# Kernel tuning notes

Hardware: AMD Instinct MI355X
Metric: run time of the kernel (lower is better)

Reference implementation:

```python
"""Hybrid bidirectional encoder block (Hymba-style parallel head groups).

One layer = three sandwich-normed sub-layers on the residual stream:
  1. hybrid token mixer: one combined input projection whose columns are split
     between (A) banded sliding-window GQA with rotary and a learned per-head
     sink logit (window +-128) and (B) bidirectional multi-scale retention
     (RetNet chunkwise form, one scan per direction, separate learned decays),
     per-group output norms, concatenation, one output projection;
  2. cross-attention (4 heads) into 256 memory tokens;
  3. dense SwiGLU FFN.
Inputs: x (BATCH, SEQ, D_MODEL), mem (BATCH, 256, D_MODEL), per-layer params
stacked on a leading DEPTH axis. Output: (BATCH, SEQ, D_MODEL).
"""
import jax, jax.numpy as jnp
from jax import lax

D_MODEL = 1024
BATCH = 4
SEQ = 8192
DEPTH = 1

N_MEM = 256
ATTN_HEADS = 8
ATTN_KV_HEADS = 2
ATTN_HEAD_DIM = 64
ATTN_WIDTH = ATTN_HEADS * ATTN_HEAD_DIM
ATTN_KV_WIDTH = ATTN_KV_HEADS * ATTN_HEAD_DIM
WINDOW = 128
BLOCK = 128
RET_HEADS = 4
RET_HEAD_DIM = 128
RET_WIDTH = RET_HEADS * RET_HEAD_DIM
RET_CHUNK = 128
MIX_WIDTH = ATTN_WIDTH + RET_WIDTH
IN_COLS = ATTN_WIDTH + 2 * ATTN_KV_WIDTH + 4 * RET_WIDTH
XA_HEADS = 4
XA_HEAD_DIM = D_MODEL // XA_HEADS
D_FF = -(-(8 * D_MODEL) // (3 * 256)) * 256
ROPE_THETA = 10000.0
EPS = 1e-6


def rms_norm(x, w):
    xf = x.astype(jnp.float32)
    y = xf * lax.rsqrt(jnp.mean(xf * xf, axis=-1, keepdims=True) + EPS)
    return (y * w.astype(jnp.float32)).astype(x.dtype)


def rope(x):
    S, d = x.shape[1], x.shape[-1]
    inv_freq = ROPE_THETA ** (-jnp.arange(0, d, 2, dtype=jnp.float32) / d)
    ang = jnp.arange(S, dtype=jnp.float32)[:, None] * inv_freq[None, :]
    cos = jnp.cos(ang)[None, :, None, :]
    sin = jnp.sin(ang)[None, :, None, :]
    xf = x.astype(jnp.float32)
    x1, x2 = xf[..., : d // 2], xf[..., d // 2:]
    return jnp.concatenate([x1 * cos - x2 * sin, x1 * sin + x2 * cos], axis=-1).astype(x.dtype)


def window_attention(q, k, v, sink):
    B, S = q.shape[0], q.shape[1]
    nb = S // BLOCK
    G = ATTN_HEADS // ATTN_KV_HEADS
    qb = q.reshape(B, nb, BLOCK, ATTN_KV_HEADS, G, ATTN_HEAD_DIM)
    pad = ((0, 0), (BLOCK, BLOCK), (0, 0), (0, 0))
    kp = jnp.pad(k, pad).reshape(B, nb + 2, BLOCK, ATTN_KV_HEADS, ATTN_HEAD_DIM)
    vp = jnp.pad(v, pad).reshape(B, nb + 2, BLOCK, ATTN_KV_HEADS, ATTN_HEAD_DIM)
    kw = jnp.concatenate([kp[:, :-2], kp[:, 1:-1], kp[:, 2:]], axis=2)
    vw = jnp.concatenate([vp[:, :-2], vp[:, 1:-1], vp[:, 2:]], axis=2)
    s = jnp.einsum('bnqhgd,bnkhd->bhgnqk', qb, kw).astype(jnp.float32) * (ATTN_HEAD_DIM ** -0.5)
    blk = jnp.arange(nb)[:, None, None]
    qpos = blk * BLOCK + jnp.arange(BLOCK)[None, :, None]
    kpos = (blk - 1) * BLOCK + jnp.arange(3 * BLOCK)[None, None, :]
    valid = (jnp.abs(qpos - kpos) <= WINDOW) & (kpos >= 0) & (kpos < S)
    s = jnp.where(valid, s, -jnp.inf)
    sk = sink.astype(jnp.float32).reshape(ATTN_KV_HEADS, G)[None, :, :, None, None, None]
    m = jnp.maximum(jnp.max(s, axis=-1, keepdims=True), sk)
    p = jnp.exp(s - m)
    p = p / (jnp.sum(p, axis=-1, keepdims=True) + jnp.exp(sk - m))
    o = jnp.einsum('bhgnqk,bnkhd->bnqhgd', p.astype(v.dtype), vw)
    return o.reshape(B, S, ATTN_WIDTH)


def retention_scan(q, k, v, log_gamma, strict):
    C = q.shape[3]
    idx = jnp.arange(C, dtype=jnp.float32)
    diff = idx[:, None] - idx[None, :]
    mask = (diff > 0) if strict else (diff >= 0)
    lg = log_gamma[:, None, None]
    dmask = jnp.where(mask[None], jnp.exp(jnp.where(mask[None], diff[None], 0.0) * lg), 0.0)
    s = jnp.einsum('bhncd,bhnmd->bhncm', q, k) * dmask[None, :, None].astype(q.dtype)
    intra = jnp.einsum('bhncm,bhnme->bhnce', s, v)
    k_dec = k * jnp.exp((C - 1 - idx)[None, :] * log_gamma[:, None])[None, :, None, :, None].astype(k.dtype)
    kv = jnp.einsum('bhncd,bhnce->nbhde', k_dec, v)
    chunk_decay = jnp.exp(C * log_gamma).astype(kv.dtype)[None, :, None, None]

    def step(state, kv_n):
        return state * chunk_decay + kv_n, state

    _, prev = lax.scan(step, jnp.zeros_like(kv[0]), kv)
    q_dec = q * jnp.exp((idx + 1)[None, :] * log_gamma[:, None])[None, :, None, :, None].astype(q.dtype)
    inter = jnp.einsum('bhncd,nbhde->bhnce', q_dec, prev)
    return intra + inter


def retention(q, k, v, g, decay_fwd, decay_bwd, gn_w):
    B, S = q.shape[0], q.shape[1]
    N = S // RET_CHUNK
    q = rope(q)
    k = rope(k) * (RET_HEAD_DIM ** -0.5)

    def chunk(t):
        return t.transpose(0, 2, 1, 3).reshape(B, RET_HEADS, N, RET_CHUNK, RET_HEAD_DIM)

    lg_f = jax.nn.log_sigmoid(decay_fwd.astype(jnp.float32))
    lg_b = jax.nn.log_sigmoid(decay_bwd.astype(jnp.float32))
    y_f = retention_scan(chunk(q), chunk(k), chunk(v), lg_f, False).reshape(B, RET_HEADS, S, RET_HEAD_DIM)
    y_b = retention_scan(chunk(q[:, ::-1]), chunk(k[:, ::-1]), chunk(v[:, ::-1]), lg_b, True)
    y_b = y_b.reshape(B, RET_HEADS, S, RET_HEAD_DIM)[:, :, ::-1]
    y = (y_f + y_b).transpose(0, 2, 1, 3).astype(jnp.float32)
    mu = jnp.mean(y, axis=-1, keepdims=True)
    var = jnp.mean(jnp.square(y - mu), axis=-1, keepdims=True)
    yn = ((y - mu) * lax.rsqrt(var + EPS)).reshape(B, S, RET_WIDTH) * gn_w.astype(jnp.float32)
    return (jax.nn.silu(g.astype(jnp.float32)) * yn).astype(g.dtype)


def setup_inputs(seed: int = 0) -> dict:
    key = jax.random.key(seed)
    ks = jax.random.split(key, 24)
    f32 = jnp.float32

    def w(k, shape, fan_in):
        return jax.random.normal(k, shape, f32) * (fan_in ** -0.5)

    def gain(k, n):
        return 1.0 + 0.05 * jax.random.normal(k, (DEPTH, n), f32)

    base = 1.0 - jnp.exp2(-5.0 - jnp.arange(RET_HEADS, dtype=f32))
    base_logit = jnp.log(base / (1.0 - base))
    return {
        "x": jax.random.normal(ks[0], (BATCH, SEQ, D_MODEL), f32),
        "mem": jax.random.normal(ks[1], (BATCH, N_MEM, D_MODEL), f32),
        "norm_mix_pre": gain(ks[2], D_MODEL),
        "norm_mix_post": gain(ks[3], D_MODEL),
        "w_in": w(ks[4], (DEPTH, D_MODEL, IN_COLS), D_MODEL),
        "attn_sink": 0.5 * jax.random.normal(ks[5], (DEPTH, ATTN_HEADS), f32),
        "attn_out_norm": gain(ks[6], ATTN_WIDTH),
        "ret_decay_fwd": base_logit[None] + 0.1 * jax.random.normal(ks[7], (DEPTH, RET_HEADS), f32),
        "ret_decay_bwd": base_logit[None] + 0.1 * jax.random.normal(ks[8], (DEPTH, RET_HEADS), f32),
        "ret_gn": gain(ks[9], RET_WIDTH),
        "w_out": w(ks[10], (DEPTH, MIX_WIDTH, D_MODEL), MIX_WIDTH),
        "norm_xa_pre": gain(ks[11], D_MODEL),
        "norm_xa_post": gain(ks[12], D_MODEL),
        "norm_mem": gain(ks[13], D_MODEL),
        "xa_wq": w(ks[14], (DEPTH, D_MODEL, D_MODEL), D_MODEL),
        "xa_wkv": w(ks[15], (DEPTH, D_MODEL, 2 * D_MODEL), D_MODEL),
        "xa_wo": w(ks[16], (DEPTH, D_MODEL, D_MODEL), D_MODEL),
        "norm_ffn_pre": gain(ks[17], D_MODEL),
        "norm_ffn_post": gain(ks[18], D_MODEL),
        "ffn_w_gu": w(ks[19], (DEPTH, D_MODEL, 2 * D_FF), D_MODEL),
        "ffn_w_down": w(ks[20], (DEPTH, D_FF, D_MODEL), D_FF),
    }


def reference(x, mem, norm_mix_pre, norm_mix_post, w_in, attn_sink, attn_out_norm,
              ret_decay_fwd, ret_decay_bwd, ret_gn, w_out, norm_xa_pre, norm_xa_post,
              norm_mem, xa_wq, xa_wkv, xa_wo, norm_ffn_pre, norm_ffn_post,
              ffn_w_gu, ffn_w_down):
    B, S, _ = x.shape
    M = mem.shape[1]
    o_k = ATTN_WIDTH
    o_v = o_k + ATTN_KV_WIDTH
    o_r = o_v + ATTN_KV_WIDTH
    for l in range(DEPTH):
        h = rms_norm(x, norm_mix_pre[l])
        z = h @ w_in[l]
        aq = z[..., :o_k].reshape(B, S, ATTN_HEADS, ATTN_HEAD_DIM)
        ak = z[..., o_k:o_v].reshape(B, S, ATTN_KV_HEADS, ATTN_HEAD_DIM)
        av = z[..., o_v:o_r].reshape(B, S, ATTN_KV_HEADS, ATTN_HEAD_DIM)
        rq, rk, rv, rg = jnp.split(z[..., o_r:], 4, axis=-1)
        a = window_attention(rope(aq), rope(ak), av, attn_sink[l])
        a = rms_norm(a, attn_out_norm[l])
        r = retention(rq.reshape(B, S, RET_HEADS, RET_HEAD_DIM),
                      rk.reshape(B, S, RET_HEADS, RET_HEAD_DIM),
                      rv.reshape(B, S, RET_HEADS, RET_HEAD_DIM),
                      rg, ret_decay_fwd[l], ret_decay_bwd[l], ret_gn[l])
        mix = jnp.concatenate([a, r], axis=-1) @ w_out[l]
        x = x + rms_norm(mix, norm_mix_post[l])

        h = rms_norm(x, norm_xa_pre[l])
        mn = rms_norm(mem, norm_mem[l])
        q = (h @ xa_wq[l]).reshape(B, S, XA_HEADS, XA_HEAD_DIM)
        kv = (mn @ xa_wkv[l]).reshape(B, M, 2, XA_HEADS, XA_HEAD_DIM)
        s = jnp.einsum('bshd,bmhd->bhsm', q, kv[:, :, 0]).astype(jnp.float32) * (XA_HEAD_DIM ** -0.5)
        p = jax.nn.softmax(s, axis=-1).astype(x.dtype)
        xo = jnp.einsum('bhsm,bmhd->bshd', p, kv[:, :, 1]).reshape(B, S, D_MODEL) @ xa_wo[l]
        x = x + rms_norm(xo, norm_xa_post[l])

        h = rms_norm(x, norm_ffn_pre[l])
        gate, up = jnp.split(h @ ffn_w_gu[l], 2, axis=-1)
        f = (jax.nn.silu(gate) * up) @ ffn_w_down[l]
        x = x + rms_norm(f, norm_ffn_post[l])
    return x
```

## Files before the change

kernel.hip:

```cpp
#include <hip/hip_runtime.h>
#include <hip/hip_cooperative_groups.h>
#include <cstdio>
#include <cstdint>
#include <cmath>
namespace cg = cooperative_groups;
namespace pg8 {
#define PG8_LAS __attribute__((address_space(3)))
typedef unsigned short bf16_t;
typedef short bf16x8 __attribute__((ext_vector_type(8)));
typedef float f32x4 __attribute__((ext_vector_type(4)));
typedef unsigned u32x4 __attribute__((ext_vector_type(4)));
constexpr int BM = 256, BK = 64, HALF = 128, HTB = HALF * BK * 2  , STAGE_BYTES = 8 * HTB, NXCD = 8, WGM = 4;

__host__ __device__ __forceinline__ int lds_byte(int r, int c) { const int st = (r >> 4) * 2 + (c >> 5), rr = r & 15, cc = c & 31, ob = rr * 64 + cc * 2; return st * 1024 + (ob ^ (((ob >> 9) & 1) << 5)); }
__host__ __device__ __forceinline__ void stage_rc(int b, int& R, int& C) { const int st = b / 1024, sb = b % 1024, swz = sb ^ (((sb >> 9) & 1) << 5); R = (st >> 1) * 16 + swz / 64; C = (st & 1) * 32 + (swz % 64) / 2; }
__host__ __device__ __forceinline__ int perm32(int rho) { const int n = rho >> 4, i = rho & 15; return 8 * (i >> 2) + 4 * n + (i & 3); }

struct Unit { int pm, pn; };
struct Gemm { const bf16_t* A; const bf16_t* Bt; int M, N, K; int lda, ldb; int ppb; size_t bstrideB; };

struct StaticOrder {
    int nM, nN, nwg, G, c;
    __host__ __device__ void init(int M, int N, int G_, int c_) { nM = M / BM; nN = N / BM; nwg = nM * nN; G = G_; c = c_; }
    __host__ __device__ bool next(int i, Unit& u) const {
        const long L = (long)i * G + c; if (L >= nwg) return false;
        int wgid = (int)L; { const int q = nwg / NXCD, r = nwg % NXCD, xcd = wgid % NXCD, off = wgid / NXCD; wgid = (xcd < r ? xcd * (q + 1) : r * (q + 1) + (xcd - r) * q) + off; }
        const int nig = WGM * nN, gid = wgid / nig, fm = gid * WGM, gsz = (nM - fm) < WGM ? (nM - fm) : WGM;
        u.pm = fm + ((wgid % nig) % gsz); u.pn = (wgid % nig) / gsz; return true;
    }
    __device__ __forceinline__ void a_ready(const Unit&) const {}
    __device__ __forceinline__ void done(const Unit&) const {}
};

typedef __bf16 bf16v2 __attribute__((ext_vector_type(2)));
__device__ __forceinline__ unsigned cvt_pk_bf16(float lo, float hi) { bf16v2 v = {(__bf16)lo, (__bf16)hi}; return __builtin_bit_cast(unsigned, v); }
struct EpiBf16 {
    static constexpr bool PERM = true, AFTER_DRAIN = false;
    bf16_t* O; int ldc; float sc; const float* rs; const float* cs;
    __device__ __forceinline__ void operator()(const f32x4 (&acc)[2][2][4][2], const Unit& u, int wr, int wc, int fr, int fq) const {
        const int row0 = u.pm * BM + wr * 64 + fr; const int col0 = u.pn * BM + wc * 64 + 8 * fq;
        f32x4 c0[2], c1[2];
#pragma unroll
        for (int bj = 0; bj < 2; ++bj) { c0[bj] = (f32x4){sc, sc, sc, sc}; c1[bj] = c0[bj];
            if (cs) { c0[bj] = c0[bj] * *(const f32x4*)(cs + col0 + bj * 32); c1[bj] = c1[bj] * *(const f32x4*)(cs + col0 + bj * 32 + 4); } }
#pragma unroll
        for (int ai = 0; ai < 2; ++ai)
#pragma unroll
            for (int m = 0; m < 4; ++m) { bf16_t* rowp = O + (size_t)(row0 + ai * HALF + m * 16) * ldc + col0; const float rr = rs ? rs[row0 + ai * HALF + m * 16] : 1.0f;
#pragma unroll
                for (int bj = 0; bj < 2; ++bj) { f32x4 v0 = acc[ai][bj][m][0] * (c0[bj] * rr), v1 = acc[ai][bj][m][1] * (c1[bj] * rr);
                    u32x4 w; w.x = cvt_pk_bf16(v0[0], v0[1]); w.y = cvt_pk_bf16(v0[2], v0[3]); w.z = cvt_pk_bf16(v1[0], v1[1]); w.w = cvt_pk_bf16(v1[2], v1[3]);
                    *(u32x4*)(rowp + bj * 32) = w; } }
    }
};
struct EpiSoftmax {
    static constexpr bool PERM = true, AFTER_DRAIN = false;
    bf16_t* O; int ldc; const float* rs; PG8_LAS unsigned char* scr;
    __device__ __forceinline__ void operator()(f32x4 (&acc)[2][2][4][2], const Unit& u, int wr, int wc, int fr, int fq) const {
        const int row0 = u.pm * BM + wr * 64 + fr; const int col0 = u.pn * BM + wc * 64 + 8 * fq;
        PG8_LAS float* PM = (PG8_LAS float*)scr; PG8_LAS float* PS = PM + 1024;
#pragma unroll
        for (int ai = 0; ai < 2; ++ai)
#pragma unroll
            for (int m = 0; m < 4; ++m) { const int rl = ai * HALF + wr * 64 + m * 16 + fr; const float rr = rs[u.pm * BM + rl]; float mx = -INFINITY;
#pragma unroll
                for (int bj = 0; bj < 2; ++bj)
#pragma unroll
                    for (int n = 0; n < 2; ++n) { const f32x4 v = acc[ai][bj][m][n] * rr; acc[ai][bj][m][n] = v; mx = fmaxf(mx, fmaxf(fmaxf(v[0], v[1]), fmaxf(v[2], v[3]))); }
                mx = fmaxf(mx, __shfl_xor(mx, 16)); mx = fmaxf(mx, __shfl_xor(mx, 32));
                if (fq == 0) PM[rl * 4 + wc] = mx; }
        asm volatile("s_waitcnt lgkmcnt(0)" ::: "memory"); __builtin_amdgcn_s_barrier(); asm volatile("" ::: "memory");
#pragma unroll
        for (int ai = 0; ai < 2; ++ai)
#pragma unroll
            for (int m = 0; m < 4; ++m) { const int rl = ai * HALF + wr * 64 + m * 16 + fr; const f32x4 m4 = *(const PG8_LAS f32x4*)(PM + rl * 4);
                const float mrow = fmaxf(fmaxf(m4[0], m4[1]), fmaxf(m4[2], m4[3])); float sm = 0.f;
#pragma unroll
                for (int bj = 0; bj < 2; ++bj)
#pragma unroll
                    for (int n = 0; n < 2; ++n) { f32x4 v = acc[ai][bj][m][n];
                        v[0] = __builtin_amdgcn_exp2f(v[0] - mrow); v[1] = __builtin_amdgcn_exp2f(v[1] - mrow); v[2] = __builtin_amdgcn_exp2f(v[2] - mrow); v[3] = __builtin_amdgcn_exp2f(v[3] - mrow);
                        acc[ai][bj][m][n] = v; sm += (v[0] + v[1]) + (v[2] + v[3]); }
                sm += __shfl_xor(sm, 16); sm += __shfl_xor(sm, 32);
                if (fq == 0) PS[rl * 4 + wc] = sm; }
        asm volatile("s_waitcnt lgkmcnt(0)" ::: "memory"); __builtin_amdgcn_s_barrier(); asm volatile("" ::: "memory");
#pragma unroll
        for (int ai = 0; ai < 2; ++ai)
#pragma unroll
            for (int m = 0; m < 4; ++m) { const int rl = ai * HALF + wr * 64 + m * 16 + fr; const f32x4 s4 = *(const PG8_LAS f32x4*)(PS + rl * 4);
                const float inv = 1.0f / ((s4[0] + s4[1]) + (s4[2] + s4[3])); bf16_t* rowp = O + (size_t)(u.pm * BM + rl) * ldc + col0;
#pragma unroll
                for (int bj = 0; bj < 2; ++bj) { const f32x4 v0 = acc[ai][bj][m][0] * inv, v1 = acc[ai][bj][m][1] * inv;
                    u32x4 w; w.x = cvt_pk_bf16(v0[0], v0[1]); w.y = cvt_pk_bf16(v0[2], v0[3]); w.z = cvt_pk_bf16(v1[0], v1[1]); w.w = cvt_pk_bf16(v1[2], v1[3]);
                    *(u32x4*)(rowp + bj * 32) = w; } }
        (void)row0;
    }
};
__device__ __forceinline__ float silu_f(float x) { return x * __builtin_amdgcn_rcpf(1.0f + __builtin_amdgcn_exp2f(-1.44269504089f * x)); }
struct EpiSwiglu {
    static constexpr bool PERM = true, AFTER_DRAIN = false;
    bf16_t* O; int ldc; const float* rs;
    __device__ __forceinline__ void operator()(const f32x4 (&acc)[2][2][4][2], const Unit& u, int wr, int wc, int fr, int fq) const {
        const int row0 = u.pm * BM + wr * 64 + fr; const int col0 = u.pn * HALF + wc * 32 + 8 * fq;
#pragma unroll
        for (int ai = 0; ai < 2; ++ai)
#pragma unroll
            for (int m = 0; m < 4; ++m) { bf16_t* rowp = O + (size_t)(row0 + ai * HALF + m * 16) * ldc + col0;
                const float rr = rs[row0 + ai * HALF + m * 16];
                const f32x4 g0 = acc[ai][0][m][0] * rr, g1 = acc[ai][0][m][1] * rr, u0 = acc[ai][1][m][0] * rr, u1 = acc[ai][1][m][1] * rr;
                u32x4 w;
                w.x = cvt_pk_bf16(silu_f(g0[0]) * u0[0], silu_f(g0[1]) * u0[1]); w.y = cvt_pk_bf16(silu_f(g0[2]) * u0[2], silu_f(g0[3]) * u0[3]);
                w.z = cvt_pk_bf16(silu_f(g1[0]) * u1[0], silu_f(g1[1]) * u1[1]); w.w = cvt_pk_bf16(silu_f(g1[2]) * u1[2], silu_f(g1[3]) * u1[3]);
                *(u32x4*)rowp = w; }
    }
};

template <class Epi, class Sched, bool ALIGN_EPI = false, bool SP2 = false>
__device__ __forceinline__ void gemm_phase(PG8_LAS unsigned char* lds, const Gemm g, const Sched& S, const Epi& E) {
    const int tid = threadIdx.x, wid = __builtin_amdgcn_readfirstlane(tid >> 6), lane = tid & 63, wr = wid >> 2, wc = wid & 3, fr = lane & 15, fq = lane >> 4;
    const int K = g.K, nt = K / BK;
    unsigned voffA[2], voffB[2], voffB1[2];
#pragma unroll
    for (int i = 0; i < 2; ++i) { int R, C; stage_rc(tid * 16 + i * 8192, R, C); const int Rb = Epi::PERM ? (64 * (R >> 5) + perm32(R & 31)) : R, Rb1 = Epi::PERM ? Rb + 32 : R + HALF;
        voffA[i] = (unsigned)(R * g.lda + C) * 2u; voffB[i] = (unsigned)(Rb * g.ldb + C) * 2u; voffB1[i] = (unsigned)(Rb1 * g.ldb + C) * 2u; }
    const size_t kstep = (size_t)(BK * 2);
    const size_t hstepA = (size_t)HALF * g.lda * 2, hstepB = (size_t)HALF * g.ldb * 2;
    const size_t tstepA = 2 * hstepA, tstepB = 2 * hstepB;
#define PG8_BOFF(u) ((g.ppb ? (size_t)((u).pm / g.ppb) * g.bstrideB * 2 : (size_t)0) + (size_t)(u).pn * tstepB)
    const unsigned ldsw = (unsigned)wid * 1024u;
    const int aoff = lds_byte(wr * 64 + fr, fq * 8), boff = lds_byte(wc * 32 + fr, fq * 8);
#define PG8_SA(b, h) (((b) * 2 + (h)) * HTB)
#define PG8_SB(b, h) ((4 + (b) * 2 + (h)) * HTB)
#define PG8_STAGE(bufoff, gbase, voff) do { _Pragma("unroll") for (int _i = 0; _i < 2; ++_i) \
        __builtin_amdgcn_global_load_lds((const unsigned*)((const char*)(gbase) + (voff)[_i]), (PG8_LAS unsigned*)(lds + (bufoff) + ldsw + _i * 8192), 16, 0, 0); } while (0)
#define PG8_LDA(dst, b, h) do { _Pragma("unroll") for (int m = 0; m < 4; ++m) _Pragma("unroll") for (int k = 0; k < 2; ++k) dst[m][k] = *(const PG8_LAS bf16x8*)(lds + PG8_SA(b, h) + aoff + m * 2048 + k * 1024); } while (0)
#define PG8_LDB(dst, b, h) do { _Pragma("unroll") for (int n = 0; n < 2; ++n) _Pragma("unroll") for (int k = 0; k < 2; ++k) dst[n][k] = *(const PG8_LAS bf16x8*)(lds + PG8_SB(b, h) + boff + n * 2048 + k * 1024); } while (0)
#define PG8_MMA(ai, bj, At, Bt) do { __builtin_amdgcn_s_setprio(1); _Pragma("unroll") for (int m = 0; m < 4; ++m) _Pragma("unroll") for (int n = 0; n < 2; ++n) _Pragma("unroll") for (int k = 0; k < 2; ++k) \
        acc[ai][bj][m][n] = __builtin_amdgcn_mfma_f32_16x16x32_bf16(Bt[n][k], At[m][k], acc[ai][bj][m][n], 0, 0, 0); __builtin_amdgcn_s_setprio(0); } while (0)
#define PG8_WAIT_V(n) asm volatile("s_waitcnt vmcnt(" #n ")" ::: "memory")
#define PG8_WAIT_L(n) asm volatile("s_waitcnt lgkmcnt(" #n ")" ::: "memory")
#define PG8_BAR __builtin_amdgcn_s_barrier()
#define PG8_SCHED __builtin_amdgcn_sched_barrier(0)
    Unit cur, nxt; int ui = 0;
    if (!S.next(0, cur)) return;
    f32x4 acc[2][2][4][2];
#pragma unroll
    for (int a = 0; a < 2; ++a)
#pragma unroll
        for (int b = 0; b < 2; ++b)
#pragma unroll
            for (int m = 0; m < 4; ++m)
#pragma unroll
                for (int n = 0; n < 2; ++n) acc[a][b][m][n] = (f32x4){0.f, 0.f, 0.f, 0.f};
    bf16x8 At[4][2], B0[2][2], B1[2][2];
    const char* cA = (const char*)g.A + (size_t)cur.pm * tstepA; const char* cB = (const char*)g.Bt + PG8_BOFF(cur);
    S.a_ready(cur);
    if constexpr (SP2) {
        PG8_STAGE(PG8_SB(0, 0), cB, voffB); PG8_STAGE(PG8_SB(0, 1), cB, voffB1); PG8_STAGE(PG8_SA(0, 0), cA, voffA); PG8_STAGE(PG8_SA(0, 1), cA + hstepA, voffA);
        if (wr == 1) PG8_BAR;
        PG8_WAIT_V(2); PG8_BAR;
        PG8_STAGE(PG8_SB(1, 0), cB + kstep, voffB); PG8_STAGE(PG8_SA(1, 0), cA + kstep, voffA); PG8_STAGE(PG8_SB(1, 1), cB + kstep, voffB1);
        PG8_WAIT_V(6); PG8_BAR;
    } else {
        PG8_STAGE(PG8_SB(0, 0), cB, voffB); PG8_STAGE(PG8_SA(0, 0), cA, voffA); PG8_STAGE(PG8_SB(0, 1), cB, voffB1); PG8_STAGE(PG8_SA(0, 1), cA + hstepA, voffA);
        if (wr == 1) PG8_BAR;
        PG8_WAIT_V(4); PG8_BAR;
        PG8_STAGE(PG8_SB(1, 0), cB + kstep, voffB); PG8_STAGE(PG8_SA(1, 0), cA + kstep, voffA); PG8_STAGE(PG8_SB(1, 1), cB + kstep, voffB1);
        PG8_WAIT_V(6); PG8_BAR;
    }
    for (;;) {
        const bool has_next = S.next(ui + 1, nxt);
        const char* nA = has_next ? (const char*)g.A + (size_t)nxt.pm * tstepA : cA; const char* nB = has_next ? (const char*)g.Bt + PG8_BOFF(nxt) : cB;
        for (int t = 0; t < nt; t += 2) {
            const bool last = (t == nt - 2);
            const char* a1 = cA + (size_t)(t + 1) * kstep;
            const char* a2 = last ? nA : cA + (size_t)(t + 2) * kstep; const char* b2 = last ? nB : cB + (size_t)(t + 2) * kstep;
            const char* a3 = a2 + kstep; const char* b3 = b2 + kstep;
            if (last && has_next) S.a_ready(nxt);
            if constexpr (SP2) {
            PG8_LDB(B0, 0, 0); PG8_LDB(B1, 0, 1); PG8_SCHED; PG8_LDA(At, 0, 0); PG8_STAGE(PG8_SA(1, 1), a1 + hstepA, voffA);
            PG8_WAIT_V(8); PG8_WAIT_L(0); PG8_BAR; PG8_MMA(0, 0, At, B0); PG8_MMA(0, 1, At, B1); PG8_BAR; PG8_SCHED;
            PG8_LDA(At, 0, 1); PG8_STAGE(PG8_SB(0, 0), b2, voffB); PG8_STAGE(PG8_SB(0, 1), b2, voffB1); PG8_STAGE(PG8_SA(0, 0), a2, voffA);
            PG8_WAIT_V(8); PG8_WAIT_L(0); PG8_BAR; PG8_MMA(1, 0, At, B0); PG8_MMA(1, 1, At, B1); PG8_BAR; PG8_SCHED;
            PG8_LDB(B0, 1, 0); PG8_LDB(B1, 1, 1); PG8_SCHED; PG8_LDA(At, 1, 0); PG8_STAGE(PG8_SA(0, 1), a2 + hstepA, voffA);
            PG8_WAIT_V(8); PG8_WAIT_L(0); PG8_BAR; PG8_MMA(0, 0, At, B0); PG8_MMA(0, 1, At, B1); PG8_BAR; PG8_SCHED;
            PG8_LDA(At, 1, 1); PG8_STAGE(PG8_SB(1, 0), b3, voffB); PG8_STAGE(PG8_SB(1, 1), b3, voffB1); PG8_STAGE(PG8_SA(1, 0), a3, voffA);
            PG8_WAIT_V(8); PG8_WAIT_L(0); PG8_BAR; PG8_MMA(1, 0, At, B0); PG8_MMA(1, 1, At, B1); PG8_BAR; PG8_SCHED;
            } else {
            PG8_LDB(B0, 0, 0); PG8_SCHED; PG8_LDA(At, 0, 0); PG8_STAGE(PG8_SA(1, 1), a1 + hstepA, voffA);
            PG8_WAIT_L(8); PG8_BAR; PG8_WAIT_L(0); PG8_MMA(0, 0, At, B0); PG8_BAR; PG8_SCHED;
            PG8_LDB(B1, 0, 1); PG8_STAGE(PG8_SB(0, 0), b2, voffB);
            PG8_BAR; PG8_WAIT_L(0); PG8_MMA(0, 1, At, B1); PG8_BAR;
            PG8_LDA(At, 0, 1); PG8_STAGE(PG8_SA(0, 0), a2, voffA);
            PG8_BAR; PG8_WAIT_L(0); PG8_MMA(1, 0, At, B0); PG8_BAR; PG8_SCHED;
            PG8_STAGE(PG8_SB(0, 1), b2, voffB1);
            PG8_WAIT_V(6); PG8_BAR; PG8_MMA(1, 1, At, B1); PG8_BAR;
            PG8_LDB(B0, 1, 0); PG8_SCHED; PG8_LDA(At, 1, 0); PG8_STAGE(PG8_SA(0, 1), a2 + hstepA, voffA);
            PG8_WAIT_L(8); PG8_BAR; PG8_WAIT_L(0); PG8_MMA(0, 0, At, B0); PG8_BAR; PG8_SCHED;
            PG8_LDB(B1, 1, 1); PG8_STAGE(PG8_SB(1, 0), b3, voffB);
            PG8_BAR; PG8_WAIT_L(0); PG8_MMA(0, 1, At, B1); PG8_BAR;
            PG8_LDA(At, 1, 1); PG8_STAGE(PG8_SA(1, 0), a3, voffA);
            PG8_BAR; PG8_WAIT_L(0); PG8_MMA(1, 0, At, B0); PG8_BAR; PG8_SCHED;
            PG8_STAGE(PG8_SB(1, 1), b3, voffB1);
            PG8_WAIT_V(6); PG8_BAR; PG8_MMA(1, 1, At, B1); PG8_BAR;
            }
        }
        if constexpr (ALIGN_EPI) { if (wr == 0) PG8_BAR; }
        if constexpr (!Epi::AFTER_DRAIN) { E(acc, cur, wr, wc, fr, fq); S.done(cur); }
        if (!has_next) break;
#pragma unroll
        for (int a = 0; a < 2; ++a)
#pragma unroll
            for (int b = 0; b < 2; ++b)
#pragma unroll
                for (int m = 0; m < 4; ++m)
#pragma unroll
                    for (int n = 0; n < 2; ++n) acc[a][b][m][n] = (f32x4){0.f, 0.f, 0.f, 0.f};
        cur = nxt; cA = nA; cB = nB; ++ui;
        if constexpr (ALIGN_EPI) { if (wr == 1) PG8_BAR; }
    }
    PG8_WAIT_V(0);
    if constexpr (!ALIGN_EPI) { if (wr == 0) PG8_BAR; }
    PG8_BAR;
    if constexpr (Epi::AFTER_DRAIN) { E.fused(acc, cur, wr, wc, fr, fq, lds, wid, lane); S.done(cur); }
#undef PG8_BOFF
#undef PG8_SA
#undef PG8_SB
#undef PG8_STAGE
#undef PG8_LDA
#undef PG8_LDB
#undef PG8_MMA
#undef PG8_WAIT_V
#undef PG8_WAIT_L
#undef PG8_BAR
#undef PG8_SCHED
}
// ... 100 lines not shown
            if (og + 1u == (tg + 1u) * nx) xb_add(&bar[XB_TOPGEN], 1u);
            else XB_SPIN(xb_ld(&bar[XB_TOPGEN]) == tg, bar);
            __builtin_amdgcn_fence(__ATOMIC_ACQUIRE, "agent");
            xb_add(&bar[XB_XGEN(b.x)], 1u);
            asm volatile("s_waitcnt vmcnt(0)" ::: "memory");
        } else {
            XB_SPIN(xb_ld(&bar[XB_XGEN(b.x)]) == gen, bar);
            __builtin_amdgcn_fence(__ATOMIC_ACQUIRE, "agent");
            asm volatile("s_waitcnt vmcnt(0)" ::: "memory");
        }
    }
    __syncthreads();
}

DI void p0_transpose_item(const float* W, int K, int N, bf16_t* WT, int k0, int n0, int drow0, LAS float* scr, int lane, const float* wk) {
    float wv[32];
#pragma unroll
    for (int i = 0; i < 32; ++i) { const int kk = 2 * i + (lane >> 5); wv[i] = W[(size_t)(k0 + kk) * N + n0 + (lane & 31)]; }
    const float wk0 = wk ? wk[k0 + lane] : 1.0f;
#pragma unroll
    for (int i = 0; i < 32; ++i) { const int kk = 2 * i + (lane >> 5); scr[kk * 33 + (lane & 31)] = wv[i] * __shfl(wk0, kk); }
    asm volatile("s_waitcnt lgkmcnt(0)" ::: "memory");
    const int c = lane & 7;
#pragma unroll
    for (int j = 0; j < 4; ++j) { const int n = (lane >> 3) + 8 * j; const LAS float* s = scr + (8 * c) * 33 + n;
        u32x4 o; o.x = pk2(s[0 * 33], s[1 * 33]); o.y = pk2(s[2 * 33], s[3 * 33]); o.z = pk2(s[4 * 33], s[5 * 33]); o.w = pk2(s[6 * 33], s[7 * 33]);
        *(u32x4*)(WT + (size_t)(drow0 + n) * K + k0 + 8 * c) = o; }
    asm volatile("s_waitcnt lgkmcnt(0)" ::: "memory");
}
DI void p0_transpose(const float* W, int K, int N, bf16_t* WT, int item, bool gu, LAS float* scr, int lane, bool win = false, const float* wk = nullptr) {
    const int nblk = N / 32, kb = item / nblk, nb = item % nblk, n0 = 32 * nb;
    int dr = n0;
    if (win) { dr = n0 < 1792 ? n0 : (n0 < 2304 ? n0 + 512 : n0 - 512); }
    if (gu) { const int j = n0 < FF ? n0 : n0 - FF; dr = 256 * (j / 128) + 64 * ((j % 128) >> 5) + (n0 < FF ? 0 : 32); }
    p0_transpose_item(W, K, N, WT, 64 * kb, n0, dr, scr, lane, wk);
}
DI void rms_row_to_bf16(const float* xrow, const float* w, bf16_t* orow, int lane) {
    const f32x4* xr = (const f32x4*)xrow + lane; const f32x4* wr = (const f32x4*)w + lane;
    f32x4 v[4]; float s = 0.f;
#pragma unroll
    for (int j = 0; j < 4; ++j) { v[j] = xr[64 * j]; s += (v[j].x * v[j].x + v[j].y * v[j].y) + (v[j].z * v[j].z + v[j].w * v[j].w); }
    const float r = 1.0f / sqrtf(wave_sum(s) * (1.0f / D) + EPS);
    u32x2* o8 = (u32x2*)orow + lane;
#pragma unroll
    for (int j = 0; j < 4; ++j) { const f32x4 ww = wr[64 * j]; u32x2 o; o.x = pk2(v[j].x * r * ww.x, v[j].y * r * ww.y); o.y = pk2(v[j].z * r * ww.z, v[j].w * r * ww.w); o8[64 * j] = o; }
}
DI void p1_late_weights(const Args& a, ldsp lds, int gw, int NGW, int wave, int lane) {
    unsigned char* ws = a.ws; LAS float* scr = (LAS float*)(lds + wave * 16384);
    constexpr int I_SQ = 16 * 32, I_GU = 16 * 176, I_DN = 44 * 32;
    for (int it = gw; it < I_SQ + I_GU + I_DN; it += NGW) {
        int r = it;
        if (r < I_SQ) { p0_transpose(a.in[10], D, D, (bf16_t*)(ws + WS_WOUT), r, false, scr, lane); continue; } r -= I_SQ;
        if (r < I_GU) { p0_transpose(a.in[19], D, 2 * FF, (bf16_t*)(ws + WS_WGU), r, true, scr, lane, false, a.in[17]); continue; } r -= I_GU;
        p0_transpose(a.in[20], FF, D, (bf16_t*)(ws + WS_WDN), r, false, scr, lane);
    }
}
DI void row_copy_rs(const float* xrow, bf16_t* orow, float* rsp, int lane) {
    const f32x4* xr = (const f32x4*)xrow + lane; f32x4 v[4]; float s = 0.f;
#pragma unroll
    for (int j = 0; j < 4; ++j) { v[j] = xr[64 * j]; s += (v[j].x * v[j].x + v[j].y * v[j].y) + (v[j].z * v[j].z + v[j].w * v[j].w); }
    s = wave_sum(s);
    u32x2* o8 = (u32x2*)orow + lane;
#pragma unroll
    for (int j = 0; j < 4; ++j) { u32x2 o; o.x = pk2(v[j].x, v[j].y); o.y = pk2(v[j].z, v[j].w); o8[64 * j] = o; }
    if (lane == 0) *rsp = 1.0f / sqrtf(s * (1.0f / D) + EPS);
}
DI void p0_prologue(const Args& a, ldsp lds, int wave, int lane) {
// ... 15 lines not shown
    }
    {
        const int gt = blockIdx.x * 512 + threadIdx.x, NT = gridDim.x * 512;
        f32x2* r64 = (f32x2*)(ws + WS_ROPE64); f32x2* r128 = (f32x2*)(ws + WS_ROPE128);
        for (int e = gt; e < S * 96; e += NT) {
            const int s = e / 96, j = e % 96;
            const int i = j < 32 ? j : j - 32; const float dd = j < 32 ? 64.f : 128.f;
            const float inv_freq = powf(10000.0f, -(float)(2 * i) / dd);
            const float ang = (float)s * inv_freq;
            const double ad = (double)ang; const double nn = rint(ad * 0.15915494309189535); const float rr = (float)(ad - nn * 6.283185307179586);
            const f32x2 cs = {cosf(rr), sinf(rr)};
            if (j < 32) r64[s * 32 + i] = cs; else r128[s * 64 + i] = cs;
        }
    }
    for (int m = 2 * gw; m < T; m += 2 * NGW) {
        const f32x4* xr = (const f32x4*)(a.in[0] + (size_t)m * D) + lane; f32x4 v[8]; float s0 = 0.f, s1 = 0.f;
#pragma unroll
        for (int j = 0; j < 8; ++j) v[j] = __builtin_nontemporal_load(xr + 64 * j);
#pragma unroll
        for (int j = 0; j < 4; ++j) { s0 += (v[j].x * v[j].x + v[j].y * v[j].y) + (v[j].z * v[j].z + v[j].w * v[j].w); s1 += (v[4 + j].x * v[4 + j].x + v[4 + j].y * v[4 + j].y) + (v[4 + j].z * v[4 + j].z + v[4 + j].w * v[4 + j].w); }
        s0 = wave_sum(s0); s1 = wave_sum(s1);
        u32x2* o8 = (u32x2*)((bf16_t*)(ws + WS_H) + (size_t)m * D) + lane;
#pragma unroll
        for (int j = 0; j < 8; ++j) { u32x2 o; o.x = pk2(v[j].x, v[j].y); o.y = pk2(v[j].z, v[j].w); o8[64 * j] = o; }
        if (lane == 0) { float* rp = (float*)(ws + WS_R0) + m; rp[0] = 1.0f / sqrtf(s0 * (1.0f / D) + EPS); rp[1] = 1.0f / sqrtf(s1 * (1.0f / D) + EPS); }
    }
    for (int mm = gw; mm < MT; mm += NGW) rms_row_to_bf16(a.in[1] + (size_t)mm * D, a.in[13], (bf16_t*)(ws + WS_MN) + (size_t)mm * D, lane);
}

template <bool BASE_BF16, bool OUT_BF16, bool ASQ = false>
DI void rowwise_phase(const bf16_t* Y, const void* base, const float* wpost, void* outp, float* rnext, int wave, int lane, const float* asq = nullptr) {
    const int gw = blockIdx.x * 8 + wave, NGW = gridDim.x * 8;
    for (int row0 = 2 * gw; row0 < T; row0 += 2 * NGW) {
        f32x4 y[2][4], bv[2][4]; u32x2 yu[2][4], bu[2][4]; f32x4 q0[2], q1[2];
#pragma unroll
        for (int t = 0; t < 2; ++t) { const size_t row = (size_t)(row0 + t);
#pragma unroll
            for (int j = 0; j < 4; ++j) { yu[t][j] = __builtin_nontemporal_load((const u32x2*)(Y + row * D) + lane + 64 * j);
                if (BASE_BF16) bu[t][j] = ((const u32x2*)((const bf16_t*)base + row * D) + lane)[64 * j];
                else bv[t][j] = ((const f32x4*)((const float*)base + row * D) + lane)[64 * j]; }
            if (ASQ) { q0[t] = *(const f32x4*)(asq + row * 8); q1[t] = *(const f32x4*)(asq + row * 8 + 4); } }
#pragma unroll
        for (int t = 0; t < 2; ++t) { const size_t row = (size_t)(row0 + t); float ss = 0.f;
#pragma unroll
            for (int j = 0; j < 4; ++j) { const u32x2 u = yu[t][j];
                if (BASE_BF16) { const u32x2 q = bu[t][j]; bv[t][j].x = __uint_as_float(q.x << 16); bv[t][j].y = __uint_as_float(q.x & 0xffff0000u); bv[t][j].z = __uint_as_float(q.y << 16); bv[t][j].w = __uint_as_float(q.y & 0xffff0000u); }
                y[t][j].x = __uint_as_float(u.x << 16); y[t][j].y = __uint_as_float(u.x & 0xffff0000u); y[t][j].z = __uint_as_float(u.y << 16); y[t][j].w = __uint_as_float(u.y & 0xffff0000u);
                ss += (y[t][j].x * y[t][j].x + y[t][j].y * y[t][j].y) + (y[t][j].z * y[t][j].z + y[t][j].w * y[t][j].w); }
            float eps_r = EPS;
            if (ASQ)
                eps_r = EPS * ((((q0[t].x + q0[t].y) + (q0[t].z + q0[t].w)) + ((q1[t].x + q1[t].y) + (q1[t].z + q1[t].w))) * (1.0f / 512.0f) + EPS);
            const float r = 1.0f / sqrtf(wave_sum(ss) * (1.0f / D) + eps_r);
            float s1 = 0.f;
#pragma unroll
            for (int j = 0; j < 4; ++j) { const f32x4 ww = ((const f32x4*)wpost + lane)[64 * j]; f32x4 x1 = bv[t][j] + y[t][j] * r * ww;
                if (OUT_BF16) { u32x2 o; o.x = pk2(x1.x, x1.y); o.y = pk2(x1.z, x1.w); ((u32x2*)((bf16_t*)outp + row * D) + lane)[64 * j] = o;
                    x1.x = __uint_as_float(o.x << 16); x1.y = __uint_as_float(o.x & 0xffff0000u); x1.z = __uint_as_float(o.y << 16); x1.w = __uint_as_float(o.y & 0xffff0000u); }
                else __builtin_nontemporal_store(x1, (f32x4*)((float*)outp + row * D) + lane + 64 * j);
                s1 += (x1.x * x1.x + x1.y * x1.y) + (x1.z * x1.z + x1.w * x1.w); }
            if (rnext) { s1 = wave_sum(s1); if (lane == 0) rnext[row] = 1.0f / sqrtf(s1 * (1.0f / D) + EPS); }
        }
    }
}

DI void rope8(bf16x8 lo, bf16x8 hi, const f32x2* tab, float sc, float (&o1)[8], float (&o2)[8]) {
    const f32x4* t4 = (const f32x4*)tab;
#pragma unroll
    for (int i = 0; i < 4; ++i) { const f32x4 cs = t4[i];
        { const float x1 = bf2f(lo[2 * i]), x2 = bf2f(hi[2 * i]); o1[2 * i] = (x1 * cs.x - x2 * cs.y) * sc; o2[2 * i] = (x1 * cs.y + x2 * cs.x) * sc; }
        { const float x1 = bf2f(lo[2 * i + 1]), x2 = bf2f(hi[2 * i + 1]); o1[2 * i + 1] = (x1 * cs.z - x2 * cs.w) * sc; o2[2 * i + 1] = (x1 * cs.w + x2 * cs.z) * sc; } }
}
DI void rope8t(bf16x8 lo, bf16x8 hi, const f32x4 (&t4)[4], float sc, float (&o1)[8], float (&o2)[8]) {
#pragma unroll
    for (int i = 0; i < 4; ++i) { const f32x4 cs = t4[i];
        { const float x1 = bf2f(lo[2 * i]), x2 = bf2f(hi[2 * i]); o1[2 * i] = (x1 * cs.x - x2 * cs.y) * sc; o2[2 * i] = (x1 * cs.y + x2 * cs.x) * sc; }
        { const float x1 = bf2f(lo[2 * i + 1]), x2 = bf2f(hi[2 * i + 1]); o1[2 * i + 1] = (x1 * cs.z - x2 * cs.w) * sc; o2[2 * i + 1] = (x1 * cs.w + x2 * cs.z) * sc; } }
}
DI bf16x8 pack8(const float (&v)[8]) { u32x4 w; w.x = pk2(v[0], v[1]); w.y = pk2(v[2], v[3]); w.z = pk2(v[4], v[5]); w.w = pk2(v[6], v[7]); return __builtin_bit_cast(bf16x8, w); }
DI bf16x8 pack44(f32x4 a, f32x4 b) { u32x4 w; w.x = pk2(a.x, a.y); w.y = pk2(a.z, a.w); w.z = pk2(b.x, b.y); w.w = pk2(b.z, b.w); return __builtin_bit_cast(bf16x8, w); }
DI bf16x8 ld8(const bf16_t* p) { return *(const bf16x8*)p; }
DI bf16x8 lds8(ldsp p) { return *(const LAS bf16x8*)p; }
DI bf16x8 lds44(ldsp p0, ldsp p1) { const bf16x4 a = *(const LAS bf16x4*)p0, b = *(const LAS bf16x4*)p1; return __builtin_shufflevector(a, b, 0, 1, 2, 3, 4, 5, 6, 7); }
DI void sts8(ldsp p, bf16x8 v) { *(LAS bf16x8*)p = v; }
DI void sts1(ldsp p, short v) { *(LAS short*)p = v; }
DI unsigned short f2bf1(float f) { return (unsigned short)(pk2(f, 0.f) & 0xffffu); }

constexpr int WA_KSTR = 144, WA_VSTR = 1040, WA_VOFF = 512 * WA_KSTR;
template <int QLO, int QHI>
DI void wa_chunk(ldsp lds, int kb, int ch, int half, int n, int fr, int fq, const bf16x8 (&qf)[4][2], f32x4 (&O)[4][4], float (&mrun)[4], float (&lsum)[4], const int (&klo_)[4], const int (&krng)[4]) {
                f32x4 sc[2][4];
#pragma unroll
                for (int kt = 0; kt < 2; ++kt)
// ... 403 lines not shown
```

Before: 1.232 ms.

## Change GEMM B-tile row permutation and widen rowwise-phase vector accesses

Changes the permuted B-row mapping so the second half of each B tile is a plain HALF-row offset from the first. This removes the separate voffB1 offset registers, and the epilogue column layout and gate/up weight transpose mapping are updated to match. The rowwise residual-norm phase now loads and stores 16-byte vectors (8 bf16 per lane) instead of 8-byte ones, halving the number of memory instructions. The risk is inconsistency between the staging permutation, the epilogue column offsets and the transposed weight layout.

```diff
diff --git a/kernel.hip b/kernel.hip
--- a/kernel.hip
+++ b/kernel.hip
@@ -38,11 +38,11 @@
     static constexpr bool PERM = true, AFTER_DRAIN = false;
     bf16_t* O; int ldc; float sc; const float* rs; const float* cs;
     __device__ __forceinline__ void operator()(const f32x4 (&acc)[2][2][4][2], const Unit& u, int wr, int wc, int fr, int fq) const {
-        const int row0 = u.pm * BM + wr * 64 + fr; const int col0 = u.pn * BM + wc * 64 + 8 * fq;
+        const int row0 = u.pm * BM + wr * 64 + fr; const int col0 = u.pn * BM + wc * 32 + 8 * fq;
         f32x4 c0[2], c1[2];
 #pragma unroll
         for (int bj = 0; bj < 2; ++bj) { c0[bj] = (f32x4){sc, sc, sc, sc}; c1[bj] = c0[bj];
-            if (cs) { c0[bj] = c0[bj] * *(const f32x4*)(cs + col0 + bj * 32); c1[bj] = c1[bj] * *(const f32x4*)(cs + col0 + bj * 32 + 4); } }
+            if (cs) { c0[bj] = c0[bj] * *(const f32x4*)(cs + col0 + bj * HALF); c1[bj] = c1[bj] * *(const f32x4*)(cs + col0 + bj * HALF + 4); } }
 #pragma unroll
         for (int ai = 0; ai < 2; ++ai)
 #pragma unroll
@@ -50,14 +50,14 @@
 #pragma unroll
                 for (int bj = 0; bj < 2; ++bj) { f32x4 v0 = acc[ai][bj][m][0] * (c0[bj] * rr), v1 = acc[ai][bj][m][1] * (c1[bj] * rr);
                     u32x4 w; w.x = cvt_pk_bf16(v0[0], v0[1]); w.y = cvt_pk_bf16(v0[2], v0[3]); w.z = cvt_pk_bf16(v1[0], v1[1]); w.w = cvt_pk_bf16(v1[2], v1[3]);
-                    *(u32x4*)(rowp + bj * 32) = w; } }
+                    *(u32x4*)(rowp + bj * HALF) = w; } }
     }
 };
 struct EpiSoftmax {
     static constexpr bool PERM = true, AFTER_DRAIN = false;
     bf16_t* O; int ldc; const float* rs; PG8_LAS unsigned char* scr;
     __device__ __forceinline__ void operator()(f32x4 (&acc)[2][2][4][2], const Unit& u, int wr, int wc, int fr, int fq) const {
-        const int row0 = u.pm * BM + wr * 64 + fr; const int col0 = u.pn * BM + wc * 64 + 8 * fq;
+        const int row0 = u.pm * BM + wr * 64 + fr; const int col0 = u.pn * BM + wc * 32 + 8 * fq;
         PG8_LAS float* PM = (PG8_LAS float*)scr; PG8_LAS float* PS = PM + 1024;
 #pragma unroll
         for (int ai = 0; ai < 2; ++ai)
@@ -92,7 +92,7 @@
 #pragma unroll
                 for (int bj = 0; bj < 2; ++bj) { const f32x4 v0 = acc[ai][bj][m][0] * inv, v1 = acc[ai][bj][m][1] * inv;
                     u32x4 w; w.x = cvt_pk_bf16(v0[0], v0[1]); w.y = cvt_pk_bf16(v0[2], v0[3]); w.z = cvt_pk_bf16(v1[0], v1[1]); w.w = cvt_pk_bf16(v1[2], v1[3]);
-                    *(u32x4*)(rowp + bj * 32) = w; } }
+                    *(u32x4*)(rowp + bj * HALF) = w; } }
         (void)row0;
     }
 };
@@ -119,10 +119,10 @@
 __device__ __forceinline__ void gemm_phase(PG8_LAS unsigned char* lds, const Gemm g, const Sched& S, const Epi& E) {
     const int tid = threadIdx.x, wid = __builtin_amdgcn_readfirstlane(tid >> 6), lane = tid & 63, wr = wid >> 2, wc = wid & 3, fr = lane & 15, fq = lane >> 4;
     const int K = g.K, nt = K / BK;
-    unsigned voffA[2], voffB[2], voffB1[2];
-#pragma unroll
-    for (int i = 0; i < 2; ++i) { int R, C; stage_rc(tid * 16 + i * 8192, R, C); const int Rb = Epi::PERM ? (64 * (R >> 5) + perm32(R & 31)) : R, Rb1 = Epi::PERM ? Rb + 32 : R + HALF;
-        voffA[i] = (unsigned)(R * g.lda + C) * 2u; voffB[i] = (unsigned)(Rb * g.ldb + C) * 2u; voffB1[i] = (unsigned)(Rb1 * g.ldb + C) * 2u; }
+    unsigned voffA[2], voffB[2];
+#pragma unroll
+    for (int i = 0; i < 2; ++i) { int R, C; stage_rc(tid * 16 + i * 8192, R, C); const int Rb = Epi::PERM ? ((R & ~31) + perm32(R & 31)) : R;
+        voffA[i] = (unsigned)(R * g.lda + C) * 2u; voffB[i] = (unsigned)(Rb * g.ldb + C) * 2u; }
     const size_t kstep = (size_t)(BK * 2);
     const size_t hstepA = (size_t)HALF * g.lda * 2, hstepB = (size_t)HALF * g.ldb * 2;
     const size_t tstepA = 2 * hstepA, tstepB = 2 * hstepB;
@@ -156,16 +156,16 @@
     const char* cA = (const char*)g.A + (size_t)cur.pm * tstepA; const char* cB = (const char*)g.Bt + PG8_BOFF(cur);
     S.a_ready(cur);
     if constexpr (SP2) {
-        PG8_STAGE(PG8_SB(0, 0), cB, voffB); PG8_STAGE(PG8_SB(0, 1), cB, voffB1); PG8_STAGE(PG8_SA(0, 0), cA, voffA); PG8_STAGE(PG8_SA(0, 1), cA + hstepA, voffA);
+        PG8_STAGE(PG8_SB(0, 0), cB, voffB); PG8_STAGE(PG8_SB(0, 1), cB + hstepB, voffB); PG8_STAGE(PG8_SA(0, 0), cA, voffA); PG8_STAGE(PG8_SA(0, 1), cA + hstepA, voffA);
         if (wr == 1) PG8_BAR;
         PG8_WAIT_V(2); PG8_BAR;
-        PG8_STAGE(PG8_SB(1, 0), cB + kstep, voffB); PG8_STAGE(PG8_SA(1, 0), cA + kstep, voffA); PG8_STAGE(PG8_SB(1, 1), cB + kstep, voffB1);
+        PG8_STAGE(PG8_SB(1, 0), cB + kstep, voffB); PG8_STAGE(PG8_SA(1, 0), cA + kstep, voffA); PG8_STAGE(PG8_SB(1, 1), cB + hstepB + kstep, voffB);
         PG8_WAIT_V(6); PG8_BAR;
     } else {
-        PG8_STAGE(PG8_SB(0, 0), cB, voffB); PG8_STAGE(PG8_SA(0, 0), cA, voffA); PG8_STAGE(PG8_SB(0, 1), cB, voffB1); PG8_STAGE(PG8_SA(0, 1), cA + hstepA, voffA);
+        PG8_STAGE(PG8_SB(0, 0), cB, voffB); PG8_STAGE(PG8_SA(0, 0), cA, voffA); PG8_STAGE(PG8_SB(0, 1), cB + hstepB, voffB); PG8_STAGE(PG8_SA(0, 1), cA + hstepA, voffA);
         if (wr == 1) PG8_BAR;
         PG8_WAIT_V(4); PG8_BAR;
-        PG8_STAGE(PG8_SB(1, 0), cB + kstep, voffB); PG8_STAGE(PG8_SA(1, 0), cA + kstep, voffA); PG8_STAGE(PG8_SB(1, 1), cB + kstep, voffB1);
+        PG8_STAGE(PG8_SB(1, 0), cB + kstep, voffB); PG8_STAGE(PG8_SA(1, 0), cA + kstep, voffA); PG8_STAGE(PG8_SB(1, 1), cB + hstepB + kstep, voffB);
         PG8_WAIT_V(6); PG8_BAR;
     }
     for (;;) {
@@ -180,11 +180,11 @@
             if constexpr (SP2) {
             PG8_LDB(B0, 0, 0); PG8_LDB(B1, 0, 1); PG8_SCHED; PG8_LDA(At, 0, 0); PG8_STAGE(PG8_SA(1, 1), a1 + hstepA, voffA);
             PG8_WAIT_V(8); PG8_WAIT_L(0); PG8_BAR; PG8_MMA(0, 0, At, B0); PG8_MMA(0, 1, At, B1); PG8_BAR; PG8_SCHED;
-            PG8_LDA(At, 0, 1); PG8_STAGE(PG8_SB(0, 0), b2, voffB); PG8_STAGE(PG8_SB(0, 1), b2, voffB1); PG8_STAGE(PG8_SA(0, 0), a2, voffA);
+            PG8_LDA(At, 0, 1); PG8_STAGE(PG8_SB(0, 0), b2, voffB); PG8_STAGE(PG8_SB(0, 1), b2 + hstepB, voffB); PG8_STAGE(PG8_SA(0, 0), a2, voffA);
             PG8_WAIT_V(8); PG8_WAIT_L(0); PG8_BAR; PG8_MMA(1, 0, At, B0); PG8_MMA(1, 1, At, B1); PG8_BAR; PG8_SCHED;
             PG8_LDB(B0, 1, 0); PG8_LDB(B1, 1, 1); PG8_SCHED; PG8_LDA(At, 1, 0); PG8_STAGE(PG8_SA(0, 1), a2 + hstepA, voffA);
             PG8_WAIT_V(8); PG8_WAIT_L(0); PG8_BAR; PG8_MMA(0, 0, At, B0); PG8_MMA(0, 1, At, B1); PG8_BAR; PG8_SCHED;
-            PG8_LDA(At, 1, 1); PG8_STAGE(PG8_SB(1, 0), b3, voffB); PG8_STAGE(PG8_SB(1, 1), b3, voffB1); PG8_STAGE(PG8_SA(1, 0), a3, voffA);
+            PG8_LDA(At, 1, 1); PG8_STAGE(PG8_SB(1, 0), b3, voffB); PG8_STAGE(PG8_SB(1, 1), b3 + hstepB, voffB); PG8_STAGE(PG8_SA(1, 0), a3, voffA);
             PG8_WAIT_V(8); PG8_WAIT_L(0); PG8_BAR; PG8_MMA(1, 0, At, B0); PG8_MMA(1, 1, At, B1); PG8_BAR; PG8_SCHED;
             } else {
             PG8_LDB(B0, 0, 0); PG8_SCHED; PG8_LDA(At, 0, 0); PG8_STAGE(PG8_SA(1, 1), a1 + hstepA, voffA);
@@ -193,7 +193,7 @@
             PG8_BAR; PG8_WAIT_L(0); PG8_MMA(0, 1, At, B1); PG8_BAR;
             PG8_LDA(At, 0, 1); PG8_STAGE(PG8_SA(0, 0), a2, voffA);
             PG8_BAR; PG8_WAIT_L(0); PG8_MMA(1, 0, At, B0); PG8_BAR; PG8_SCHED;
-            PG8_STAGE(PG8_SB(0, 1), b2, voffB1);
+            PG8_STAGE(PG8_SB(0, 1), b2 + hstepB, voffB);
             PG8_WAIT_V(6); PG8_BAR; PG8_MMA(1, 1, At, B1); PG8_BAR;
             PG8_LDB(B0, 1, 0); PG8_SCHED; PG8_LDA(At, 1, 0); PG8_STAGE(PG8_SA(0, 1), a2 + hstepA, voffA);
             PG8_WAIT_L(8); PG8_BAR; PG8_WAIT_L(0); PG8_MMA(0, 0, At, B0); PG8_BAR; PG8_SCHED;
@@ -201,7 +201,7 @@
             PG8_BAR; PG8_WAIT_L(0); PG8_MMA(0, 1, At, B1); PG8_BAR;
             PG8_LDA(At, 1, 1); PG8_STAGE(PG8_SA(1, 0), a3, voffA);
             PG8_BAR; PG8_WAIT_L(0); PG8_MMA(1, 0, At, B0); PG8_BAR; PG8_SCHED;
-            PG8_STAGE(PG8_SB(1, 1), b3, voffB1);
+            PG8_STAGE(PG8_SB(1, 1), b3 + hstepB, voffB);
             PG8_WAIT_V(6); PG8_BAR; PG8_MMA(1, 1, At, B1); PG8_BAR;
             }
         }
@@ -368,7 +368,7 @@
     const int nblk = N / 32, kb = item / nblk, nb = item % nblk, n0 = 32 * nb;
     int dr = n0;
     if (win) { dr = n0 < 1792 ? n0 : (n0 < 2304 ? n0 + 512 : n0 - 512); }
-    if (gu) { const int j = n0 < FF ? n0 : n0 - FF; dr = 256 * (j / 128) + 64 * ((j % 128) >> 5) + (n0 < FF ? 0 : 32); }
+    if (gu) { const int j = n0 < FF ? n0 : n0 - FF; dr = 256 * (j / 128) + (j % 128) + (n0 < FF ? 0 : 128); }
     p0_transpose_item(W, K, N, WT, 64 * kb, n0, dr, scr, lane, wk);
 }
 DI void rms_row_to_bf16(const float* xrow, const float* w, bf16_t* orow, int lane) {
@@ -450,32 +450,45 @@
 DI void rowwise_phase(const bf16_t* Y, const void* base, const float* wpost, void* outp, float* rnext, int wave, int lane, const float* asq = nullptr) {
     const int gw = blockIdx.x * 8 + wave, NGW = gridDim.x * 8;
     for (int row0 = 2 * gw; row0 < T; row0 += 2 * NGW) {
-        f32x4 y[2][4], bv[2][4]; u32x2 yu[2][4], bu[2][4]; f32x4 q0[2], q1[2];
+        u32x4 yu[2][2], bu[2][2]; f32x4 bf[2][2][2]; f32x4 q0[2], q1[2];
 #pragma unroll
         for (int t = 0; t < 2; ++t) { const size_t row = (size_t)(row0 + t);
 #pragma unroll
-            for (int j = 0; j < 4; ++j) { yu[t][j] = __builtin_nontemporal_load((const u32x2*)(Y + row * D) + lane + 64 * j);
-                if (BASE_BF16) bu[t][j] = ((const u32x2*)((const bf16_t*)base + row * D) + lane)[64 * j];
-                else bv[t][j] = ((const f32x4*)((const float*)base + row * D) + lane)[64 * j]; }
+            for (int j = 0; j < 2; ++j) { yu[t][j] = __builtin_nontemporal_load((const u32x4*)(Y + row * D) + lane + 64 * j);
+                if (BASE_BF16) bu[t][j] = ((const u32x4*)((const bf16_t*)base + row * D) + lane)[64 * j];
+                else { const f32x4* bp = (const f32x4*)((const float*)base + row * D) + 2 * lane + 128 * j; bf[t][j][0] = bp[0]; bf[t][j][1] = bp[1]; } }
             if (ASQ) { q0[t] = *(const f32x4*)(asq + row * 8); q1[t] = *(const f32x4*)(asq + row * 8 + 4); } }
 #pragma unroll
-        for (int t = 0; t < 2; ++t) { const size_t row = (size_t)(row0 + t); float ss = 0.f;
-#pragma unroll
-            for (int j = 0; j < 4; ++j) { const u32x2 u = yu[t][j];
-                if (BASE_BF16) { const u32x2 q = bu[t][j]; bv[t][j].x = __uint_as_float(q.x << 16); bv[t][j].y = __uint_as_float(q.x & 0xffff0000u); bv[t][j].z = __uint_as_float(q.y << 16); bv[t][j].w = __uint_as_float(q.y & 0xffff0000u); }
-                y[t][j].x = __uint_as_float(u.x << 16); y[t][j].y = __uint_as_float(u.x & 0xffff0000u); y[t][j].z = __uint_as_float(u.y << 16); y[t][j].w = __uint_as_float(u.y & 0xffff0000u);
-                ss += (y[t][j].x * y[t][j].x + y[t][j].y * y[t][j].y) + (y[t][j].z * y[t][j].z + y[t][j].w * y[t][j].w); }
+        for (int t = 0; t < 2; ++t) { const size_t row = (size_t)(row0 + t); float ss = 0.f; float y[2][8], bv[2][8];
+#pragma unroll
+            for (int j = 0; j < 2; ++j) { const unsigned yw[4] = {yu[t][j].x, yu[t][j].y, yu[t][j].z, yu[t][j].w};
+#pragma unroll
+                for (int e = 0; e < 4; ++e) { y[j][2 * e] = __uint_as_float(yw[e] << 16); y[j][2 * e + 1] = __uint_as_float(yw[e] & 0xffff0000u); }
+                if (BASE_BF16) { const unsigned bw[4] = {bu[t][j].x, bu[t][j].y, bu[t][j].z, bu[t][j].w};
+#pragma unroll
+                    for (int e = 0; e < 4; ++e) { bv[j][2 * e] = __uint_as_float(bw[e] << 16); bv[j][2 * e + 1] = __uint_as_float(bw[e] & 0xffff0000u); } }
+                else {
+#pragma unroll
+                    for (int e = 0; e < 4; ++e) { bv[j][e] = bf[t][j][0][e]; bv[j][4 + e] = bf[t][j][1][e]; } }
+#pragma unroll
+                for (int e = 0; e < 8; ++e) ss += y[j][e] * y[j][e]; }
             float eps_r = EPS;
             if (ASQ)
                 eps_r = EPS * ((((q0[t].x + q0[t].y) + (q0[t].z + q0[t].w)) + ((q1[t].x + q1[t].y) + (q1[t].z + q1[t].w))) * (1.0f / 512.0f) + EPS);
             const float r = 1.0f / sqrtf(wave_sum(ss) * (1.0f / D) + eps_r);
             float s1 = 0.f;
 #pragma unroll
-            for (int j = 0; j < 4; ++j) { const f32x4 ww = ((const f32x4*)wpost + lane)[64 * j]; f32x4 x1 = bv[t][j] + y[t][j] * r * ww;
-                if (OUT_BF16) { u32x2 o; o.x = pk2(x1.x, x1.y); o.y = pk2(x1.z, x1.w); ((u32x2*)((bf16_t*)outp + row * D) + lane)[64 * j] = o;
-                    x1.x = __uint_as_float(o.x << 16); x1.y = __uint_as_float(o.x & 0xffff0000u); x1.z = __uint_as_float(o.y << 16); x1.w = __uint_as_float(o.y & 0xffff0000u); }
-                else __builtin_nontemporal_store(x1, (f32x4*)((float*)outp + row * D) + lane + 64 * j);
-                s1 += (x1.x * x1.x + x1.y * x1.y) + (x1.z * x1.z + x1.w * x1.w); }
+            for (int j = 0; j < 2; ++j) { const f32x4* wp = (const f32x4*)wpost + 2 * lane + 128 * j; const f32x4 w0 = wp[0], w1 = wp[1]; float x1[8];
+#pragma unroll
+                for (int e = 0; e < 4; ++e) { x1[e] = bv[j][e] + y[j][e] * r * w0[e]; x1[4 + e] = bv[j][4 + e] + y[j][4 + e] * r * w1[e]; }
+                if (OUT_BF16) { u32x4 o; o.x = pk2(x1[0], x1[1]); o.y = pk2(x1[2], x1[3]); o.z = pk2(x1[4], x1[5]); o.w = pk2(x1[6], x1[7]); ((u32x4*)((bf16_t*)outp + row * D) + lane)[64 * j] = o;
+                    const unsigned ow[4] = {o.x, o.y, o.z, o.w};
+#pragma unroll
+                    for (int e = 0; e < 4; ++e) { x1[2 * e] = __uint_as_float(ow[e] << 16); x1[2 * e + 1] = __uint_as_float(ow[e] & 0xffff0000u); } }
+                else { f32x4* op = (f32x4*)((float*)outp + row * D) + 2 * lane + 128 * j;
+                    __builtin_nontemporal_store((f32x4){x1[0], x1[1], x1[2], x1[3]}, op); __builtin_nontemporal_store((f32x4){x1[4], x1[5], x1[6], x1[7]}, op + 1); }
+#pragma unroll
+                for (int e = 0; e < 8; ++e) s1 += x1[e] * x1[e]; }
             if (rnext) { s1 = wave_sum(s1); if (lane == 0) rnext[row] = 1.0f / sqrtf(s1 * (1.0f / D) + EPS); }
         }
     }
```

New measurement: 1.207 ms. 2.0% less time.
